# Kernel optimization log

Measured on AMD Instinct MI355X. Metric: run time of the kernel, lower is better.

Reference implementation:

```python
import math
import jax, jax.numpy as jnp
from jax import lax

D_MODEL = 1024
BATCH = 8
SEQ = 4096
DEPTH = 1
DEC_BATCH = 128
DEC_SEQ = 8
PAST_LEN = 16384

HEAD_DIM = 64
A_HEADS = 16
A_KV_HEADS = 4
A_GROUP = A_HEADS // A_KV_HEADS
A_WIDTH = A_HEADS * HEAD_DIM
KV_WIDTH = A_KV_HEADS * HEAD_DIM
WINDOW = 128
BLOCK = WINDOW
ATTN_SCALE = HEAD_DIM ** -0.5
N_BUCKETS = 32
MAX_DISTANCE = 128
B_HEADS = 16
B_WIDTH = B_HEADS * HEAD_DIM
DECAY_LORA = 64
A_LORA = 64
SHIFT_W = 3 * B_WIDTH + DECAY_LORA + A_LORA
GN_EPS = 64e-5
NORM_EPS = 1e-6
IN_SIZES = (A_WIDTH, KV_WIDTH, KV_WIDTH, A_WIDTH, SHIFT_W, B_WIDTH, D_MODEL, D_MODEL)
IN_COLS = 2 * A_WIDTH + 2 * KV_WIDTH + SHIFT_W + B_WIDTH + 2 * D_MODEL
SHIFT_SIZES = (B_WIDTH, B_WIDTH, B_WIDTH, DECAY_LORA, A_LORA)


def _split(p, sizes):
    out, start = [], 0
    for n in sizes:
        out.append(p[..., start:start + n])
        start += n
    return out


def rmsnorm(x, g):
    xf = x.astype(jnp.float32)
    y = xf * lax.rsqrt(jnp.mean(xf * xf, axis=-1, keepdims=True) + NORM_EPS)
    return (y * g.astype(jnp.float32)).astype(x.dtype)


def t5_bucket(dist):
    max_exact = N_BUCKETS // 2
    d = jnp.maximum(dist, 1).astype(jnp.float32)
    large = max_exact + (jnp.log(d / max_exact) / math.log(MAX_DISTANCE / max_exact)
                         * (N_BUCKETS - max_exact)).astype(jnp.int32)
    large = jnp.minimum(large, N_BUCKETS - 1)
    return jnp.where(dist < max_exact, dist, large)


def window_bias(rel_bias, q_pos, k_pos):
    dist = q_pos[:, None] - k_pos[None, :]
    valid = (dist >= 0) & (dist <= WINDOW)
    bias = rel_bias.astype(jnp.float32)[t5_bucket(jnp.maximum(dist, 0))]
    bias = jnp.moveaxis(bias, -1, 0).reshape(A_KV_HEADS, A_GROUP, q_pos.shape[0], k_pos.shape[0])
    return bias, valid


def sink_softmax(s, sinks):
    sk = sinks.astype(jnp.float32)[..., None]
    m = jnp.maximum(jnp.max(s, axis=-1), sk)
    p = jnp.exp(s - m[..., None])
    denom = jnp.sum(p, axis=-1) + jnp.exp(sk - m)
    return p / denom[..., None]


def swa_banded(q, k, v, rel_bias, sinks):
    Bn, T = q.shape[0], q.shape[1]
    nb = T // BLOCK
    qb = q.reshape(Bn, nb, BLOCK, A_KV_HEADS, A_GROUP, HEAD_DIM)
    kb = k.reshape(Bn, nb, BLOCK, A_KV_HEADS, HEAD_DIM)
    vb = v.reshape(Bn, nb, BLOCK, A_KV_HEADS, HEAD_DIM)
    kband = jnp.concatenate([jnp.concatenate([jnp.zeros_like(kb[:, :1]), kb[:, :-1]], 1), kb], 2)
    vband = jnp.concatenate([jnp.concatenate([jnp.zeros_like(vb[:, :1]), vb[:, :-1]], 1), vb], 2)
    k_pos = jnp.arange(2 * BLOCK)
    bias, valid = window_bias(rel_bias, BLOCK + jnp.arange(BLOCK), k_pos)
    no_prev = (jnp.arange(nb)[:, None, None] == 0) & (k_pos[None, None, :] < BLOCK)
    valid_b = valid[None] & ~no_prev

    def one_sequence(args):
        qs, ks, vs = args
        s = jnp.einsum('nqhgd,nkhd->nhgqk', qs, ks, preferred_element_type=jnp.float32) * ATTN_SCALE + bias
        s = jnp.where(valid_b[:, None, None], s, -jnp.inf)
        p = sink_softmax(s, sinks)
        return jnp.einsum('nhgqk,nkhd->nqhgd', p.astype(vs.dtype), vs)

    o = lax.map(one_sequence, (qb, kband, vband))
    return o.reshape(Bn, T, A_WIDTH)


def swa_with_buffer(q, k, v, k_buf, v_buf, rel_bias, sinks):
    Bn, S = q.shape[0], q.shape[1]
    L = k_buf.shape[1]
    kc = jnp.concatenate([k_buf.astype(k.dtype), k], 1)
    vc = jnp.concatenate([v_buf.astype(v.dtype), v], 1)
    bias, valid = window_bias(rel_bias, L + jnp.arange(S), jnp.arange(L + S))
    s = jnp.einsum('bqhgd,bkhd->bhgqk', q, kc, preferred_element_type=jnp.float32) * ATTN_SCALE + bias
    s = jnp.where(valid, s, -jnp.inf)
    p = sink_softmax(s, sinks)
    o = jnp.einsum('bhgqk,bkhd->bqhgd', p.astype(vc.dtype), vc)
    return o.reshape(Bn, S, A_WIDTH), kc[:, S:], vc[:, S:]


def wkv_scan(r, w, k, v, a, b, S0):
    xs = tuple(jnp.moveaxis(t, 1, 0) for t in (r, w, k, v, a, b))

    def step(S, inp):
        rt, wt, kt, vt, at, bt = inp
        sa = jnp.einsum('bhvk,bhk->bhv', S, at)
        S = S * wt[:, :, None, :] + sa[..., None] * bt[:, :, None, :] + vt[..., None] * kt[:, :, None, :]
        return S, jnp.einsum('bhvk,bhk->bhv', S, rt)

    S_T, ys = lax.scan(step, S0.astype(jnp.float32), xs)
    return jnp.moveaxis(ys, 0, 1), S_T


def rwkv_time_mix(ps, shift0, wkv0, mu, w0, w2, a0, a2, k_k, k_a, r_k, lnx_g, lnx_b):
    Bn, T, _ = ps.shape
    prev = jnp.concatenate([shift0[:, None].astype(ps.dtype), ps[:, :-1]], 1)
    z = ps + (prev - ps) * mu
    r, k, v, wl, al = _split(z, SHIFT_SIZES)
    w_raw = -jax.nn.softplus(-(w0 + jnp.tanh(wl) @ w2)) - 0.5
    decay = jnp.exp(-jnp.exp(w_raw.astype(jnp.float32)))
    a = jax.nn.sigmoid((a0 + al @ a2).astype(jnp.float32))

    def heads(t):
        return t.reshape(Bn, T, B_HEADS, HEAD_DIM).astype(jnp.float32)

    r, k, v, a, decay = heads(r), heads(k), heads(v), heads(a), heads(decay)
    kk = k * k_k.reshape(B_HEADS, HEAD_DIM).astype(jnp.float32)
    kk = kk / jnp.maximum(jnp.sqrt(jnp.sum(kk * kk, axis=-1, keepdims=True)), 1e-12)
    k = k * (1.0 + (a - 1.0) * k_a.reshape(B_HEADS, HEAD_DIM).astype(jnp.float32))
    y, wkv_T = wkv_scan(r, decay, k, v, -kk, kk * a, wkv0)
    mean = jnp.mean(y, axis=-1, keepdims=True)
    var = jnp.mean(jnp.square(y - mean), axis=-1, keepdims=True)
    y = (y - mean) * lax.rsqrt(var + GN_EPS) * lnx_g.reshape(B_HEADS, HEAD_DIM).astype(jnp.float32) \
        + lnx_b.reshape(B_HEADS, HEAD_DIM).astype(jnp.float32)
    y = y + jnp.sum(r * k * r_k.astype(jnp.float32), axis=-1, keepdims=True) * v
    return y.reshape(Bn, T, B_WIDTH).astype(ps.dtype), wkv_T


def mixer_layer(x, k_buf, v_buf, wkv0, shift0, rel_bias, norm_g, w_in, sinks, mu, w0, w2, a0, a2,
                k_k, k_a, r_k, lnx_g, lnx_b, w_out_a, w_out_b, w_o):
    Bn, T, _ = x.shape
    h = rmsnorm(x, norm_g)
    p = jnp.einsum('btd,dc->btc', h, w_in)
    q, k, v, ga, ps, gb, ma, mb = _split(p, IN_SIZES)
    q = q.reshape(Bn, T, A_KV_HEADS, A_GROUP, HEAD_DIM)
    k = k.reshape(Bn, T, A_KV_HEADS, HEAD_DIM)
    v = v.reshape(Bn, T, A_KV_HEADS, HEAD_DIM)
    sinks_g = sinks.reshape(A_KV_HEADS, A_GROUP)
    if k_buf is None:
        o = swa_banded(q, k, v, rel_bias, sinks_g)
        keep = min(WINDOW, T)
        new_k, new_v = k[:, T - keep:], v[:, T - keep:]
        shift0 = jnp.zeros((Bn, SHIFT_W), ps.dtype)
        wkv0 = jnp.zeros((Bn, B_HEADS, HEAD_DIM, HEAD_DIM), jnp.float32)
    else:
        o, new_k, new_v = swa_with_buffer(q, k, v, k_buf, v_buf, rel_bias, sinks_g)
    ya = jnp.einsum('btc,cd->btd', o * jax.nn.silu(ga), w_out_a)
    yb_raw, wkv_T = rwkv_time_mix(ps, shift0, wkv0, mu, w0, w2, a0, a2, k_k, k_a, r_k, lnx_g, lnx_b)
    yb = jnp.einsum('btc,cd->btd', yb_raw * jax.nn.silu(gb), w_out_b)
    merged = jax.nn.sigmoid(ma) * ya + jax.nn.sigmoid(mb) * yb
    out = x + jnp.einsum('btd,de->bte', merged, w_o)
    return out, new_k, new_v, wkv_T, ps[:, -1]


def setup_inputs(seed: int = 0) -> dict:
    key = jax.random.key(seed)
    ks = jax.random.split(key, 24)

    def nrm(k, shape, scale):
        return jax.random.normal(k, shape, jnp.float32) * scale

    win = min(WINDOW, PAST_LEN)
    return {
        "x_prompt": nrm(ks[0], (BATCH, SEQ, D_MODEL), 1.0),
        "x_sample": nrm(ks[1], (DEC_BATCH, DEC_SEQ, D_MODEL), 1.0),
        "cache_k_win": nrm(ks[2], (DEPTH, DEC_BATCH, win, A_KV_HEADS, HEAD_DIM), 1.0),
        "cache_v_win": nrm(ks[3], (DEPTH, DEC_BATCH, win, A_KV_HEADS, HEAD_DIM), 1.0),
        "state_wkv": nrm(ks[4], (DEPTH, DEC_BATCH, B_HEADS, HEAD_DIM, HEAD_DIM), 0.3),
        "state_shift": nrm(ks[5], (DEPTH, DEC_BATCH, SHIFT_W), 1.0),
        "rel_bias": nrm(ks[6], (N_BUCKETS, A_HEADS), 0.3),
        "norm_g": 1.0 + nrm(ks[7], (DEPTH, D_MODEL), 0.02),
        "w_in": nrm(ks[8], (DEPTH, D_MODEL, IN_COLS), D_MODEL ** -0.5),
        "attn_sinks": nrm(ks[9], (DEPTH, A_HEADS), 0.5),
        "shift_mu": jax.random.uniform(ks[10], (DEPTH, SHIFT_W), jnp.float32),
        "rwkv_w0": jax.random.uniform(ks[11], (DEPTH, B_WIDTH), jnp.float32, -4.0, 1.0),
        "rwkv_w2": nrm(ks[12], (DEPTH, DECAY_LORA, B_WIDTH), 0.1 * DECAY_LORA ** -0.5),
        "rwkv_a0": nrm(ks[13], (DEPTH, B_WIDTH), 0.3),
        "rwkv_a2": nrm(ks[14], (DEPTH, A_LORA, B_WIDTH), 0.1 * A_LORA ** -0.5),
        "rwkv_k_k": 0.85 + nrm(ks[15], (DEPTH, B_WIDTH), 0.05),
        "rwkv_k_a": 1.0 + nrm(ks[16], (DEPTH, B_WIDTH), 0.05),
        "rwkv_r_k": nrm(ks[17], (DEPTH, B_HEADS, HEAD_DIM), 0.1),
        "lnx_g": 1.0 + nrm(ks[18], (DEPTH, B_WIDTH), 0.02),
        "lnx_b": nrm(ks[19], (DEPTH, B_WIDTH), 0.02),
        "w_out_a": nrm(ks[20], (DEPTH, A_WIDTH, D_MODEL), A_WIDTH ** -0.5),
        "w_out_b": nrm(ks[21], (DEPTH, B_WIDTH, D_MODEL), B_WIDTH ** -0.5),
        "w_o": nrm(ks[22], (DEPTH, D_MODEL, D_MODEL), D_MODEL ** -0.5),
        "final_g": 1.0 + nrm(ks[23], (D_MODEL,), 0.02),
    }


def reference(x_prompt, x_sample, cache_k_win, cache_v_win, state_wkv, state_shift, rel_bias, norm_g,
              w_in, attn_sinks, shift_mu, rwkv_w0, rwkv_w2, rwkv_a0, rwkv_a2, rwkv_k_k, rwkv_k_a,
              rwkv_r_k, lnx_g, lnx_b, w_out_a, w_out_b, w_o, final_g):
    hp, hs = x_prompt, x_sample
    pk, pv, pw, psh, sk, sv, sw, ssh = [], [], [], [], [], [], [], []
    for l in range(DEPTH):
        lw = (norm_g[l], w_in[l], attn_sinks[l], shift_mu[l], rwkv_w0[l], rwkv_w2[l], rwkv_a0[l],
              rwkv_a2[l], rwkv_k_k[l], rwkv_k_a[l], rwkv_r_k[l], lnx_g[l], lnx_b[l],
              w_out_a[l], w_out_b[l], w_o[l])
        hp, k1, v1, s1, t1 = mixer_layer(hp, None, None, None, None, rel_bias, *lw)
        hs, k2, v2, s2, t2 = mixer_layer(hs, cache_k_win[l], cache_v_win[l], state_wkv[l],
                                         state_shift[l], rel_bias, *lw)
        pk.append(k1); pv.append(v1); pw.append(s1); psh.append(t1)
        sk.append(k2); sv.append(v2); sw.append(s2); ssh.append(t2)
    y_prompt = rmsnorm(hp, final_g)
    y_sample = rmsnorm(hs, final_g)
    prompt_k_win, prompt_v_win = jnp.stack(pk), jnp.stack(pv)
    prompt_wkv, prompt_shift = jnp.stack(pw), jnp.stack(psh)
    sample_k_win, sample_v_win = jnp.stack(sk), jnp.stack(sv)
    sample_wkv, sample_shift = jnp.stack(sw), jnp.stack(ssh)
    return (y_prompt, y_sample, prompt_k_win, prompt_v_win, prompt_wkv, prompt_shift,
            sample_k_win, sample_v_win, sample_wkv, sample_shift)
```

## Files before the change

### kernel.hip

```cpp
#include <hip/hip_runtime.h>
#include <cstdio>
#include <cstdint>
#include <cmath>
namespace pg8 {
#define PG8_LAS __attribute__((address_space(3)))
typedef unsigned short bf16_t;
typedef short bf16x8 __attribute__((ext_vector_type(8)));
typedef float f32x4 __attribute__((ext_vector_type(4)));
typedef unsigned u32x4 __attribute__((ext_vector_type(4)));
constexpr int BM = 256, BK = 64, HALF = 128, HTB = HALF * BK * 2  , STAGE_BYTES = 8 * HTB, NXCD = 8, WGM = 8;

__host__ __device__ __forceinline__ int lds_byte(int r, int c) { const int st = (r >> 4) * 2 + (c >> 5), rr = r & 15, cc = c & 31, ob = rr * 64 + cc * 2; return st * 1024 + (ob ^ (((ob >> 9) & 1) << 5)); }
__host__ __device__ __forceinline__ void stage_rc(int b, int& R, int& C) { const int st = b / 1024, sb = b % 1024, swz = sb ^ (((sb >> 9) & 1) << 5); R = (st >> 1) * 16 + swz / 64; C = (st & 1) * 32 + (swz % 64) / 2; }
__host__ __device__ __forceinline__ int perm32(int rho) { const int n = rho >> 4, i = rho & 15; return 8 * (i >> 2) + 4 * n + (i & 3); }

struct Unit { int pm, pn; };
struct Gemm { const bf16_t* A; const bf16_t* Bt; int M, N, K; };

struct StaticOrder {
    int nM, nN, nwg, G, c;
    __host__ __device__ void init(int M, int N, int G_, int c_) { nM = M / BM; nN = N / BM; nwg = nM * nN; G = G_; c = c_; }
    __host__ __device__ bool next(int i, Unit& u) const {
        const long L = (long)i * G + c; if (L >= nwg) return false;
        int wgid = (int)L; { const int q = nwg / NXCD, r = nwg % NXCD, xcd = wgid % NXCD, off = wgid / NXCD; wgid = (xcd < r ? xcd * (q + 1) : r * (q + 1) + (xcd - r) * q) + off; }
// ... 108 lines not shown
                    for (int n = 0; n < 2; ++n) acc[a][b][m][n] = (f32x4){0.f, 0.f, 0.f, 0.f};
        cur = nxt; cA = nA; cB = nB; ++ui;
        if constexpr (ALIGN_EPI) { if (wr == 1) PG8_BAR; }
    }
    PG8_WAIT_V(0);
    if constexpr (!ALIGN_EPI) { if (wr == 0) PG8_BAR; }
    PG8_BAR;
    if constexpr (Epi::AFTER_DRAIN) { E.fused(acc, cur, wr, wc, fr, fq, lds, wid, lane); S.done(cur); }
#undef PG8_SA
#undef PG8_SB
#undef PG8_STAGE
#undef PG8_LDA
#undef PG8_LDB
#undef PG8_MMA
#undef PG8_WAIT_V
#undef PG8_WAIT_L
#undef PG8_BAR
#undef PG8_SCHED
}
}

constexpr int DM = 1024, NBATCH = 8, SEQ = 4096, DECB = 128, DECS = 8;
constexpr int MP = NBATCH * SEQ, MS = DECB * DECS, MT = MP + MS;
constexpr int HD = 64, NH = 16, NKV = 4, WIN = 128, KVW = 256;
constexpr int SHW = 3200, INC = 8832;
constexpr int N1A = 2560, N1B = 6400, N1 = N1A + N1B;
constexpr float NORM_EPS = 1e-6f, GN_EPS = 64e-5f;

constexpr size_t O_Y = 0;
constexpr size_t O_PKW = (size_t)MT * DM;
constexpr size_t O_PVW = O_PKW + (size_t)NBATCH * WIN * KVW;
constexpr size_t O_PWKV = O_PVW + (size_t)NBATCH * WIN * KVW;
constexpr size_t O_PSH = O_PWKV + (size_t)NBATCH * NH * HD * HD;
constexpr size_t O_SKW = O_PSH + (size_t)NBATCH * SHW;
constexpr size_t O_SVW = O_SKW + (size_t)DECB * WIN * KVW;
constexpr size_t O_SWKV = O_SVW + (size_t)DECB * WIN * KVW;
constexpr size_t O_SSH = O_SWKV + (size_t)DECB * NH * HD * HD;
constexpr size_t O_END = O_SSH + (size_t)DECB * SHW;
static_assert(O_END == 52864000, "output size");

constexpr size_t MiB = 1u << 20;
constexpr size_t WS_CTL = 0, CTL_ZERO_BYTES = 1 * MiB;
constexpr size_t WS_SS = 512 * 1024;
constexpr size_t WS_ZROW = 900 * 1024;
constexpr size_t WS_SROW = 1 * MiB;
constexpr size_t WS_W1T = 2 * MiB;
constexpr size_t WS_WAT = 20 * MiB, WS_WBT = 22 * MiB, WS_WOT = 24 * MiB;
constexpr size_t WS_XN = 26 * MiB;
constexpr size_t WS_Q = 92 * MiB;
constexpr size_t WS_K = 158 * MiB;
constexpr size_t WS_V = WS_K + (size_t)MT * KVW * 2;
constexpr size_t WS_GA = 191 * MiB;
constexpr size_t WS_PS = 257 * MiB;
constexpr size_t WS_END = 464 * MiB;
static_assert(WS_W1T + (size_t)N1 * DM * 2 <= WS_WAT && WS_V + (size_t)MT * KVW * 2 <= WS_GA && WS_PS + (size_t)MT * SHW * 2 <= WS_END, "ws map");

constexpr int CW_BAR = 4096;

constexpr int RING_BYTES = 131072;
constexpr int LDSCTL_OFF = RING_BYTES, MISC_OFF = LDSCTL_OFF + 320, SMALL_OFF = LDSCTL_OFF + 1024;
constexpr int LDS_BYTES = 163840;
constexpr int NWAVES = 8, NTHR = 512;

#define GAS __attribute__((address_space(1)))
#define LAS __attribute__((address_space(3)))
typedef unsigned short bf16;
typedef unsigned v4u __attribute__((ext_vector_type(4)));
typedef unsigned v2u __attribute__((ext_vector_type(2)));
typedef float f32x4 __attribute__((ext_vector_type(4)));
typedef float f32x16 __attribute__((ext_vector_type(16)));
typedef short bf16x8 __attribute__((ext_vector_type(8)));
typedef GAS unsigned gu32;
#define RLX_AGENT __ATOMIC_RELAXED, __HIP_MEMORY_SCOPE_AGENT
#define LDS_WAIT() asm volatile("s_waitcnt lgkmcnt(0)" ::: "memory")
#define VM_WAIT() asm volatile("s_waitcnt vmcnt(0)" ::: "memory")
__device__ __forceinline__ unsigned f2bf(float f) { unsigned u = __builtin_bit_cast(unsigned, f); return (u + 0x7fffu + ((u >> 16) & 1u)) >> 16; }
__device__ __forceinline__ unsigned pk2(float lo, float hi) { return f2bf(lo) | (f2bf(hi) << 16); }
__device__ __forceinline__ float bflo(unsigned u) { return __builtin_bit_cast(float, u << 16); }
__device__ __forceinline__ float bfhi(unsigned u) { return __builtin_bit_cast(float, u & 0xffff0000u); }
__device__ __forceinline__ float sigmoidf_(float x) { return __builtin_amdgcn_rcpf(1.0f + __expf(-x)); }

#define XB_TMO      128
#define XB_XCNT(j)  (256  + 64 * (j))
#define XB_XSUB(j)  (1280 + 64 * (j))
#define XB_XGEN(j)  (2304 + 64 * (j))
#define XB_TOP      3328
#define XB_TOPGEN   3392
#define XCD_BAR_WORDS 3456
#define XB_SPIN_CAP (1u << 23)
__device__ __forceinline__ unsigned xb_ld(unsigned* p)              { return __hip_atomic_load(p, __ATOMIC_RELAXED, __HIP_MEMORY_SCOPE_AGENT); }
__device__ __forceinline__ unsigned xb_add(unsigned* p, unsigned v) { return __hip_atomic_fetch_add(p, v, __ATOMIC_RELAXED, __HIP_MEMORY_SCOPE_AGENT); }
__device__ __forceinline__ unsigned xb_xcc_id() { return (unsigned)__builtin_amdgcn_s_getreg((3 << 11) | 20) & 0xFu; }
#define XB_SPIN(cond, bar) do { unsigned _sp = 0; while (cond) { __builtin_amdgcn_s_sleep(1); \
    if ((++_sp & 255u) == 0u) { if (xb_ld(&(bar)[XB_TMO])) break; if (_sp > XB_SPIN_CAP) { atomicAdd(&(bar)[XB_TMO], 1u); break; } } } } while (0)
struct XcdBarrier { unsigned* bar; unsigned x; volatile LAS unsigned* st; };
__device__ __forceinline__ XcdBarrier xcd_barrier_post(unsigned* bar, volatile LAS unsigned* st) {
    XcdBarrier b; b.bar = bar; b.x = xb_xcc_id(); b.st = st;
    if (threadIdx.x == 0) (void)xb_add(&bar[XB_XCNT(b.x)], 1u);
    return b;
}
__device__ __forceinline__ void xcd_barrier_complete(unsigned* bar, unsigned x, unsigned& nloc, unsigned& nx) {
    const unsigned G = gridDim.x * gridDim.y * gridDim.z;
    unsigned sum, cnt, mine, sp = 0u;
    for (;;) {
        sum = 0u; cnt = 0u; mine = 0u;
#pragma unroll
        for (unsigned j = 0; j < 16; ++j) { const unsigned c = xb_ld(&bar[XB_XCNT(j)]); sum += c; cnt += (c > 0u) ? 1u : 0u; mine = (j == x) ? c : mine; }
// ... 51 lines not shown
__device__ __forceinline__ void p0_transpose_item(const float* W, int ldw, int srccol0, int K, bf16* WT, int dstrow0, LAS float* scr, int kb, int lane) {
    const int k0 = 64 * kb;
    if (srccol0 >= 0) {
#pragma unroll 8
        for (int i = 0; i < 32; ++i) { const int kk = 2 * i + (lane >> 5); scr[kk * 33 + (lane & 31)] = W[(size_t)(k0 + kk) * ldw + srccol0 + (lane & 31)]; }
    }
    LDS_WAIT(); asm volatile("" ::: "memory");
    const int c = lane & 7;
#pragma unroll
    for (int j = 0; j < 4; ++j) { const int n = (lane >> 3) + 8 * j; const LAS float* s = scr + (8 * c) * 33 + n;
        v4u o = (v4u){0u, 0u, 0u, 0u};
        if (srccol0 >= 0) { o.x = pk2(s[0 * 33], s[1 * 33]); o.y = pk2(s[2 * 33], s[3 * 33]); o.z = pk2(s[4 * 33], s[5 * 33]); o.w = pk2(s[6 * 33], s[7 * 33]); }
        *(GAS v4u*)(WT + (size_t)(dstrow0 + n) * K + k0 + 8 * c) = o; }
    LDS_WAIT(); asm volatile("" ::: "memory");
}
__device__ __forceinline__ void rms_row_to_bf16(const float* xrow, const float* g, bf16* orow, int lane) {
    const GAS f32x4* xr = (const GAS f32x4*)xrow + lane; const GAS f32x4* gr = (const GAS f32x4*)g + lane;
    f32x4 v[4]; float s = 0.f;
#pragma unroll
    for (int j = 0; j < 4; ++j) { v[j] = xr[64 * j]; s += (v[j].x * v[j].x + v[j].y * v[j].y) + (v[j].z * v[j].z + v[j].w * v[j].w); }
    const float sc = 1.0f / sqrtf(wave_sum(s) * (1.f / DM) + NORM_EPS);
    GAS v2u* o8 = (GAS v2u*)orow + lane;
#pragma unroll
    for (int j = 0; j < 4; ++j) { const f32x4 gv = gr[64 * j]; v2u o; o.x = pk2(v[j].x * sc * gv.x, v[j].y * sc * gv.y); o.y = pk2(v[j].z * sc * gv.z, v[j].w * sc * gv.w); o8[64 * j] = o; }
}
__device__ __forceinline__ void p0_prologue(const Frame& F, const Args& AR) {
    const int lane = lane_id();
    LAS float* scr = (LAS float*)(F.lds + F.wave * 16384);
    const int gw = F.vcu * NWAVES + F.wave, NGW = F.G * NWAVES;
    constexpr int I_1 = 16 * (N1 / 32), I_S = 16 * 32, NITEMS = I_1 + 3 * I_S;
    bf16* W1T = (bf16*)(F.ws + WS_W1T);
    for (int it = gw; it < NITEMS; it += NGW) {
        int r = it;
        if (r < I_1) { const int kb = r / (N1 / 32), nb = r % (N1 / 32), n0 = 32 * nb;
            const int src = n0 < 5760 ? n0 : (n0 < 5888 ? -1 : n0 - 128);
            p0_transpose_item(AR.in[I_WIN], INC, src, DM, W1T, n0, scr, kb, lane); continue; }
        r -= I_1;
        const int which = r / I_S; r -= which * I_S;
        const float* W = which == 0 ? AR.in[I_WOA] : (which == 1 ? AR.in[I_WOB] : AR.in[I_WO]);
        bf16* WT = (bf16*)(F.ws + (which == 0 ? WS_WAT : (which == 1 ? WS_WBT : WS_WOT)));
        p0_transpose_item(W, DM, 32 * (r % 32), DM, WT, 32 * (r % 32), scr, r / 32, lane);
    }
    { bf16* SR = (bf16*)(F.ws + WS_SROW); const float* ss = AR.in[I_SSHIFT];
      for (int i = gw * 64 + lane; i < DECB * SHW / 4; i += NGW * 64) { const f32x4 v = *(const f32x4*)(ss + (size_t)i * 4); v2u w; w.x = pk2(v.x, v.y); w.y = pk2(v.z, v.w); *(v2u*)(SR + (size_t)i * 4) = w; } }
    bf16* XN = (bf16*)(F.ws + WS_XN);
    for (int m = gw; m < MT; m += NGW) {
        const float* xr = m < MP ? AR.in[I_XP] + (size_t)m * DM : AR.in[I_XS] + (size_t)(m - MP) * DM;
        rms_row_to_bf16(xr, AR.in[I_NORMG], XN + (size_t)m * DM, lane);
    }
}

struct EpiG1 {
    static constexpr bool PERM = true, AFTER_DRAIN = false;
    int part; unsigned char* ws; float* out;
    __device__ __forceinline__ void operator()(const f32x4 (&acc)[2][2][4][2], const pg8::Unit& u, int wr, int wc, int fr, int fq) const {
        bf16* dst; int ld, act = 0, valid = 256, side = 0;
        const int pn = u.pn;
        if (part == 0) {
            if (pn < 4) { dst = (bf16*)(ws + WS_Q) + pn * 256; ld = DM; }
            else if (pn == 4) { dst = (bf16*)(ws + WS_K); ld = KVW; side = 1; }
            else if (pn == 5) { dst = (bf16*)(ws + WS_V); ld = KVW; side = 2; }
            else { dst = (bf16*)(ws + WS_GA) + (pn - 6) * 256; ld = DM; act = 1; }
        } else {
            if (pn < 13) { dst = (bf16*)(ws + WS_PS) + pn * 256; ld = SHW; side = 3; if (pn == 12) valid = 128; }
            else if (pn < 17) { dst = (bf16*)(ws + WS_GA) + (pn - 13) * 256; ld = DM; act = 1; }
            else if (pn < 21) { dst = (bf16*)out + (pn - 17) * 256; ld = DM; act = 2; }
            else { dst = (bf16*)out + (size_t)MT * DM + (pn - 21) * 256; ld = DM; act = 2; }
        }
        const int rt0 = wr * 64 + fr, cit0 = wc * 32 + 8 * fq;
#pragma unroll
        for (int ai = 0; ai < 2; ++ai)
#pragma unroll
            for (int m = 0; m < 4; ++m) { bf16* rowp = dst + (size_t)(u.pm * 256 + rt0 + ai * 128 + m * 16) * ld + cit0;
#pragma unroll
                for (int bj = 0; bj < 2; ++bj) { if (bj * 128 >= valid) continue;
                    f32x4 v0 = acc[ai][bj][m][0], v1 = acc[ai][bj][m][1];
                    if (act) {
#pragma unroll
                        for (int e = 0; e < 4; ++e) { const float s0 = sigmoidf_(v0[e]), s1 = sigmoidf_(v1[e]); v0[e] = act == 1 ? v0[e] * s0 : s0; v1[e] = act == 1 ? v1[e] * s1 : s1; }
                    }
                    pg8::u32x4 w; w.x = pg8::cvt_pk_bf16(v0[0], v0[1]); w.y = pg8::cvt_pk_bf16(v0[2], v0[3]); w.z = pg8::cvt_pk_bf16(v1[0], v1[1]); w.w = pg8::cvt_pk_bf16(v1[2], v1[3]);
                    *(pg8::u32x4*)(rowp + bj * 128) = w; } }
        int r0 = rt0, c0 = cit0;
        if (side) asm volatile("" : "+v"(r0), "+v"(c0));
        if (side == 1 || side == 2) {
            if (u.pm < 128) {
                if ((u.pm & 15) == 15) { float* base = out + (side == 1 ? O_PKW : O_PVW) + (size_t)(u.pm >> 4) * WIN * KVW;
#pragma unroll
                    for (int m = 0; m < 4; ++m) { float* rp = base + (size_t)(r0 + m * 16) * KVW + c0;
#pragma unroll
                        for (int bj = 0; bj < 2; ++bj)
#pragma unroll
                            for (int n = 0; n < 2; ++n) *(f32x4*)(rp + bj * 128 + 4 * n) = acc[1][bj][m][n]; } }
            } else { float* base = out + (side == 1 ? O_SKW : O_SVW);
#pragma unroll
                for (int ai = 0; ai < 2; ++ai)
#pragma unroll
                    for (int m = 0; m < 4; ++m) { const int rs = (u.pm - 128) * 256 + r0 + ai * 128 + m * 16; float* rp = base + ((size_t)(rs >> 3) * WIN + 120 + (rs & 7)) * KVW + c0;
#pragma unroll
                        for (int bj = 0; bj < 2; ++bj)
#pragma unroll
                            for (int n = 0; n < 2; ++n) *(f32x4*)(rp + bj * 128 + 4 * n) = acc[ai][bj][m][n]; }
            }
        } else if (side == 3) {
            if (u.pm < 128) {
                if ((u.pm & 15) == 15 && wr == 1 && fr == 15) { float* rp = out + O_PSH + (size_t)(u.pm >> 4) * SHW + pn * 256 + c0;
#pragma unroll
                    for (int bj = 0; bj < 2; ++bj) { if (bj * 128 >= valid) continue;
#pragma unroll
                        for (int n = 0; n < 2; ++n) *(f32x4*)(rp + bj * 128 + 4 * n) = acc[1][bj][3][n]; } }
// ... 117 lines not shown
__device__ __forceinline__ void attn_unit(const Frame& F, const Args& AR, int unit, bf16* OB_) {
    LAS unsigned char* KL = F.lds; LAS unsigned char* VT = F.lds + AT_VT_OFF; LAS float* BT = (LAS float*)(F.lds + AT_BT_OFF);
    const bf16* Kb = (const bf16*)(F.ws + WS_K); const bf16* Vb = (const bf16*)(F.ws + WS_V);
    const int tid = F.wave * 64 + lane_id();
    __syncthreads();
    int b, kvh, n = 0;
    const bool sample = unit >= 1024;
    if (!sample) {
        kvh = unit & 3; n = (unit >> 2) & 31; b = unit >> 7;
        const int t0 = (n - 1) * 128;
#pragma unroll
        for (int it = 0; it < 4; ++it) { const int c = it * NTHR + tid, key = c >> 3, part = c & 7, tok = t0 + key; v4u val = (v4u){0u, 0u, 0u, 0u};
            if (tok >= 0) val = *(const v4u*)(Kb + (size_t)(b * SEQ + tok) * KVW + kvh * HD + part * 8);
            *(LAS v4u*)(KL + key * AT_KP + part * 16) = val; }
#pragma unroll
        for (int it = 0; it < 4; ++it) { const int c = it * NTHR + tid, key = c & 255, part = c >> 8, tok = t0 + key; v4u val = (v4u){0u, 0u, 0u, 0u};
            if (tok >= 0) val = *(const v4u*)(Vb + (size_t)(b * SEQ + tok) * KVW + kvh * HD + part * 8);
            LAS bf16* vt = (LAS bf16*)(VT + (part * 8) * AT_VP + key * 2);
            vt[0 * (AT_VP / 2)] = (bf16)val.x; vt[1 * (AT_VP / 2)] = (bf16)(val.x >> 16); vt[2 * (AT_VP / 2)] = (bf16)val.y; vt[3 * (AT_VP / 2)] = (bf16)(val.y >> 16);
            vt[4 * (AT_VP / 2)] = (bf16)val.z; vt[5 * (AT_VP / 2)] = (bf16)(val.z >> 16); vt[6 * (AT_VP / 2)] = (bf16)val.w; vt[7 * (AT_VP / 2)] = (bf16)(val.w >> 16); }
    } else {
        const int su = unit - 1024; kvh = su & 3; b = su >> 2;
        for (int c = tid; c < 160 * 8; c += NTHR) {
            { const int key = c >> 3, part = c & 7; v4u val = (v4u){0u, 0u, 0u, 0u};
              if (key < 128) { const float* src = AR.in[I_CK] + ((size_t)(b * WIN + key) * NKV + kvh) * HD + part * 8; const f32x4 a = *(const f32x4*)src, bb = *(const f32x4*)(src + 4);
                  val.x = pk2(a.x, a.y); val.y = pk2(a.z, a.w); val.z = pk2(bb.x, bb.y); val.w = pk2(bb.z, bb.w);
                  if (key >= 8) { float* d = F.out + O_SKW + ((size_t)(b * WIN + key - 8) * NKV + kvh) * HD + part * 8; *(f32x4*)d = a; *(f32x4*)(d + 4) = bb; } }
              else if (key < 136) val = *(const v4u*)(Kb + (size_t)(MP + b * DECS + key - 128) * KVW + kvh * HD + part * 8);
              *(LAS v4u*)(KL + key * AT_KP + part * 16) = val; }
            { const int key = c % 160, part = c / 160; v4u val = (v4u){0u, 0u, 0u, 0u};
              if (key < 128) { const float* src = AR.in[I_CV] + ((size_t)(b * WIN + key) * NKV + kvh) * HD + part * 8; const f32x4 a = *(const f32x4*)src, bb = *(const f32x4*)(src + 4);
                  val.x = pk2(a.x, a.y); val.y = pk2(a.z, a.w); val.z = pk2(bb.x, bb.y); val.w = pk2(bb.z, bb.w);
                  if (key >= 8) { float* d = F.out + O_SVW + ((size_t)(b * WIN + key - 8) * NKV + kvh) * HD + part * 8; *(f32x4*)d = a; *(f32x4*)(d + 4) = bb; } }
              else if (key < 136) val = *(const v4u*)(Vb + (size_t)(MP + b * DECS + key - 128) * KVW + kvh * HD + part * 8);
              LAS bf16* vt = (LAS bf16*)(VT + (part * 8) * AT_VP + key * 2);
              vt[0 * (AT_VP / 2)] = (bf16)val.x; vt[1 * (AT_VP / 2)] = (bf16)(val.x >> 16); vt[2 * (AT_VP / 2)] = (bf16)val.y; vt[3 * (AT_VP / 2)] = (bf16)(val.y >> 16);
              vt[4 * (AT_VP / 2)] = (bf16)val.z; vt[5 * (AT_VP / 2)] = (bf16)(val.z >> 16); vt[6 * (AT_VP / 2)] = (bf16)val.w; vt[7 * (AT_VP / 2)] = (bf16)(val.w >> 16); }
        }
    }
    for (int idx = tid; idx < 4 * 192; idx += NTHR) { const int g = idx / 192, d = idx - g * 192 - 32; BT[idx] = (d >= 0 && d <= 128) ? AR.in[I_RELB][(int)T5B[d] * NH + kvh * 4 + g] : -INFINITY; }
    __syncthreads();
    if (!sample) { for (int task = F.wave; task < 16; task += NWAVES) attn_task<0>(F, AR, OB_, b, kvh, n, task >> 2, task & 3); }
    else if (F.wave == 0) attn_task<1>(F, AR, OB_, b, kvh, 0, 0, 0);
}

namespace s3 {
constexpr int P68 = 136, P36 = 72;
constexpr int W2T = 0, A2T = W2T + 64 * P68, PAR = A2T + 64 * P68, YT = PAR + 12 * 256  , XCH = YT + 2 * 4608  , GCRK = XCH + 1280  , SCR = GCRK + 12 * 384;
constexpr int RM0 = 0, RM1 = 2304, IMGV = 4608, IMG2 = 9216, SCRW = 13824;
constexpr int END = SCR + 6 * SCRW;
static_assert(END <= RING_BYTES && (YT % 16) == 0 && (SCR % 16) == 0, "scan LDS map");
constexpr int R_R2 = 0, R_Y02 = 4096, R_G = 8192, R_H = 16384, R_V = 24576, R_GC = 28672, R_RK = 28928, R_SIZE = 29184, RING = 12;
constexpr size_t RING_BYTES_WG = (size_t)RING * R_SIZE;
static_assert(128 * RING_BYTES_WG <= 66 * MiB && 64 * RING_BYTES_WG <= 33 * MiB, "record rings: prompt workgroups in the XN region, sample workgroups in the K/V region");
}
typedef float f32x2_t __attribute__((ext_vector_type(2))); typedef __bf16 bf16x2_t __attribute__((ext_vector_type(2)));
__device__ __forceinline__ unsigned cvtpk(float lo, float hi) { f32x2_t v = {lo, hi}; bf16x2_t b = __builtin_convertvector(v, bf16x2_t); return __builtin_bit_cast(unsigned, b); }
__device__ __forceinline__ bf16x8 frag_nat(LAS const unsigned char* base, int pitch, int row, int col0) {
    LAS const unsigned char* p = base + row * pitch + col0 * 2; const v2u a = *(LAS const v2u*)p, b = *(LAS const v2u*)(p + 8);
    v4u w; w.x = a.x; w.y = a.y; w.z = b.x; w.w = b.y; return __builtin_bit_cast(bf16x8, w); }
__device__ __forceinline__ bf16x8 frag_perm(LAS const unsigned char* base, int pitch, int row, int c0, int hi) {
    LAS const unsigned char* p = base + row * pitch + (c0 + 4 * hi) * 2; const v2u a = *(LAS const v2u*)p, b = *(LAS const v2u*)(p + 16);
    v4u w; w.x = a.x; w.y = a.y; w.z = b.x; w.w = b.y; return __builtin_bit_cast(bf16x8, w); }
__device__ __forceinline__ bf16x8 pk8(const f32x16& x, int s) {
    v4u w; w.x = cvtpk(x[8 * s + 0], x[8 * s + 1]); w.y = cvtpk(x[8 * s + 2], x[8 * s + 3]); w.z = cvtpk(x[8 * s + 4], x[8 * s + 5]); w.w = cvtpk(x[8 * s + 6], x[8 * s + 7]); return __builtin_bit_cast(bf16x8, w); }
__device__ __forceinline__ bf16x8 pk8f(const float* x) { v4u w; w.x = cvtpk(x[0], x[1]); w.y = cvtpk(x[2], x[3]); w.z = cvtpk(x[4], x[5]); w.w = cvtpk(x[6], x[7]); return __builtin_bit_cast(bf16x8, w); }
__device__ __forceinline__ void store_rm(LAS unsigned char* base, int pitch, const f32x16& x, int q, int hi) {
#pragma unroll
    for (int r = 0; r < 16; r += 2) { const unsigned w = cvtpk(x[r], x[r + 1]);
        *(LAS bf16*)(base + crow(r, hi) * pitch + 2 * q) = (bf16)w; *(LAS bf16*)(base + crow(r + 1, hi) * pitch + 2 * q) = (bf16)(w >> 16); }
}
__device__ __forceinline__ void store16bf(unsigned char* p, const f32x16& x) {
    v4u a, b; a.x = cvtpk(x[0], x[1]); a.y = cvtpk(x[2], x[3]); a.z = cvtpk(x[4], x[5]); a.w = cvtpk(x[6], x[7]); b.x = cvtpk(x[8], x[9]); b.y = cvtpk(x[10], x[11]); b.z = cvtpk(x[12], x[13]); b.w = cvtpk(x[14], x[15]);
    *(v4u*)p = a; *(v4u*)(p + 16) = b; }
__device__ __forceinline__ f32x16 load16bf(const unsigned char* p) {
    const v4u a = *(const v4u*)p, b = *(const v4u*)(p + 16);
    return (f32x16){bflo(a.x), bfhi(a.x), bflo(a.y), bfhi(a.y), bflo(a.z), bfhi(a.z), bflo(a.w), bfhi(a.w), bflo(b.x), bfhi(b.x), bflo(b.y), bfhi(b.y), bflo(b.z), bfhi(b.z), bflo(b.w), bfhi(b.w)}; }
#define MFMA32(a, b, c) __builtin_amdgcn_mfma_f32_32x32x16_bf16((a), (b), (c), 0, 0, 0)
#define ZERO16 ((f32x16){0.f, 0.f, 0.f, 0.f, 0.f, 0.f, 0.f, 0.f, 0.f, 0.f, 0.f, 0.f, 0.f, 0.f, 0.f, 0.f})
#define DPPV(x, ctrl, rowmask) __builtin_bit_cast(float, __builtin_amdgcn_update_dpp(0, __builtin_bit_cast(int, (x)), (ctrl), (rowmask), 0xF, true))
__device__ __forceinline__ float tanh_fast(float x) { return 1.0f - 2.0f * __builtin_amdgcn_rcpf(__expf(2.0f * x) + 1.0f); }
__device__ __forceinline__ float xhalf_sum(float x) { return x + __shfl_xor(x, 32); }

__device__ __forceinline__ void s1_stage(LAS unsigned char* stg, const bf16* PS, size_t row0, const bf16* vrow, int col0, int nrows, int lane) {
    v4u x[5];
#pragma unroll
    for (int i = 0; i < 5; ++i) { const int p = lane + 64 * i; int row = p >> 3; const int piece = p & 7; if (row > nrows) row = nrows;
        const bf16* rp = (row == 0 && vrow) ? vrow : PS + (row0 + row - 1) * SHW;
        if (i < 4 || lane < 8) x[i] = *(const v4u*)(rp + col0 + piece * 8); }
#pragma unroll
    for (int i = 0; i < 5; ++i) { const int p = lane + 64 * i; const int row = p >> 3, piece = p & 7;
        if (i < 4 || lane < 8) { LAS unsigned char* d = stg + row * 136 + piece * 16; *(LAS v2u*)d = (v2u){x[i].x, x[i].y}; *(LAS v2u*)(d + 8) = (v2u){x[i].z, x[i].w}; } }
}
__device__ __forceinline__ f32x4 s1_z4(LAS const unsigned char* stg, int t, int off, f32x4 mu, bool act) {
    const v2u cu = *(LAS const v2u*)(stg + (t + 1) * 136 + off), pu = *(LAS const v2u*)(stg + t * 136 + off);
    const f32x4 cur = {bflo(cu.x), bfhi(cu.x), bflo(cu.y), bfhi(cu.y)}, prv = {bflo(pu.x), bfhi(pu.x), bflo(pu.y), bfhi(pu.y)};
    f32x4 z = cur + (prv - cur) * mu;
    if (!act) z = (f32x4){0.f, 0.f, 0.f, 0.f};
    return z;
}

__device__ __forceinline__ void s1_chunk(const Args& AR, LAS unsigned char* L, LAS unsigned char* scr, unsigned char* rec, LAS float* gcrk, const bf16* PS, size_t row0, const bf16* vrow  , int h, int ntok, int lane_) {
    int lane = lane_; asm volatile("" : "+v"(lane));
    const int t = lane & 31, hh = lane >> 5;
    const bool act = t < ntok;
    LAS unsigned char* stg = scr + s3::RM0;
    float lw[32]; unsigned asgp[16];
// ... 226 lines not shown
        for (int r = 0; r < 16; ++r) YT[crow(r, hi) * 36 + q] = Y[r];
    }
    {
        const int t = q, hh = hi;
        float y[16]; float s1 = 0.f, s2 = 0.f;
#pragma unroll
        for (int u = 0; u < 4; ++u) { const f32x4 v = *(LAS const f32x4*)(YT + t * 36 + 8 * u + 4 * hh); y[4 * u] = v.x; y[4 * u + 1] = v.y; y[4 * u + 2] = v.z; y[4 * u + 3] = v.w;
            s1 += (v.x + v.y) + (v.z + v.w); s2 += (v.x * v.x + v.y * v.y) + (v.z * v.z + v.w * v.w); }
        s1 = xhalf_sum(s1); s2 = xhalf_sum(s2);
        volatile LAS float* XCH = (volatile LAS float*)(L + s3::XCH);
        volatile LAS unsigned* FLG = (volatile LAS unsigned*)(L + s3::XCH + 1024);
        const int par = cnt & 1;
        if (hh == 0) { XCH[((par * 2 + vt) * 32 + t) * 2] = s1; XCH[((par * 2 + vt) * 32 + t) * 2 + 1] = s2; }
        asm volatile("s_waitcnt lgkmcnt(0)" ::: "memory");
        if (lane == 0) FLG[vt] = cnt + 1u;
        { unsigned spin = 0; while (FLG[vt ^ 1] < cnt + 1u) { __builtin_amdgcn_s_sleep(1); if (++spin > (1u << 22)) break; } }
        asm volatile("" ::: "memory");
        const float o1 = XCH[((par * 2 + (vt ^ 1)) * 32 + t) * 2], o2 = XCH[((par * 2 + (vt ^ 1)) * 32 + t) * 2 + 1];
        const float mean = (s1 + o1) * (1.0f / 64.0f), var = fmaxf((s2 + o2) * (1.0f / 64.0f) - mean * mean, 0.f);
        const float rstd = 1.0f / sqrtf(var + GN_EPS);
        const float rk = gcrk[64 + t];
        if (q < ntok) {
#pragma unroll
            for (int e = 0; e < 2; ++e) { const v4u vv = Vp[e];
                const float vf[8] = {bflo(vv.x), bfhi(vv.x), bflo(vv.y), bfhi(vv.y), bflo(vv.z), bfhi(vv.z), bflo(vv.w), bfhi(vv.w)};
#pragma unroll
                for (int e2 = 0; e2 < 2; ++e2) { const int u = 2 * e + e2, chb = 32 * vt + 8 * u + 4 * hh;
                    const f32x4 lg = *(LAS const f32x4*)(L + s3::PAR + 5 * 256 + chb * 4), lb = *(LAS const f32x4*)(L + s3::PAR + 6 * 256 + chb * 4);
                    const float gt[4] = {bflo(gv[u].x), bfhi(gv[u].x), bflo(gv[u].y), bfhi(gv[u].y)};
                    float o[4];
#pragma unroll
                    for (int j = 0; j < 4; ++j) o[j] = ((y[4 * u + j] - mean) * rstd * lg[j] + lb[j] + rk * vf[4 * e2 + j]) * gt[j];
                    v2u w; w.x = cvtpk(o[0], o[1]); w.y = cvtpk(o[2], o[3]); *(v2u*)(op + 8 * u) = w; } }
        }
    }
#pragma unroll
    for (int mt = 0; mt < 2; ++mt) { f32x16 acc = unpack16(Ha[mt], Hb[mt]);
#pragma unroll
        for (int g = 0; g < 4; ++g) { const f32x4 gc = *(LAS const f32x4*)(gcrk + 32 * mt + 8 * g + 4 * hi);
            acc[4 * g + 0] += gc.x * ST[mt][4 * g + 0]; acc[4 * g + 1] += gc.y * ST[mt][4 * g + 1]; acc[4 * g + 2] += gc.z * ST[mt][4 * g + 2]; acc[4 * g + 3] += gc.w * ST[mt][4 * g + 3]; }
#pragma unroll
        for (int kp = 0; kp < 2; ++kp) { acc = MFMA32(Gp[mt][kp][0], Sb[kp][0], acc); acc = MFMA32(Gp[mt][kp][1], Sb[kp][1], acc); }
        ST[mt] = acc; }
}

__device__ __forceinline__ void scan_wg(const Frame& F, const Args& AR, int w, bf16* OB_, unsigned& s2cnt) {
    LAS unsigned char* L = F.lds;
    int lane = lane_id(); asm volatile("" : "+v"(lane));
    const int wave = F.wave, tid = wave * 64 + lane;
    const bool sample = w >= 128;
    const int h = sample ? ((w - 128) * 32) >> 7 : (w & 15);
    const int nch = sample ? 1 : SEQ / 32, nitems = sample ? 32 : nch, ntok = sample ? DECS : 32;
    const bf16* PS = (const bf16*)(F.ws + WS_PS); const bf16* GB = (const bf16*)(F.ws + WS_GA);
    unsigned char* ring = F.ws + (sample ? WS_K + (size_t)(w - 128) * s3::RING_BYTES_WG : WS_XN + (size_t)w * s3::RING_BYTES_WG);
    __syncthreads();
    if (tid < 2) ((LAS unsigned*)(L + s3::XCH + 1024))[tid] = 0u;
    {
        const int j = tid >> 3, cb = (tid & 7) * 8;
        const float* p = AR.in[I_W2] + (size_t)j * DM + h * HD + cb; const f32x4 a0 = *(const f32x4*)p, a1 = *(const f32x4*)(p + 4);
        const float* p2 = AR.in[I_A2] + (size_t)j * DM + h * HD + cb; const f32x4 b0 = *(const f32x4*)p2, b1 = *(const f32x4*)(p2 + 4);
        const float wv[8] = {a0.x, a0.y, a0.z, a0.w, a1.x, a1.y, a1.z, a1.w}, av[8] = {b0.x, b0.y, b0.z, b0.w, b1.x, b1.y, b1.z, b1.w};
#pragma unroll
        for (int i = 0; i < 8; ++i) { *(LAS bf16*)(L + s3::W2T + (cb + i) * s3::P68 + 2 * j) = (bf16)cvtpk(wv[i], 0.f); *(LAS bf16*)(L + s3::A2T + (cb + i) * s3::P68 + 2 * j) = (bf16)cvtpk(av[i], 0.f); }
        for (int idx = tid; idx < 12 * 64; idx += NTHR) { const int arr = idx >> 6, c = idx & 63; const float* src;
            switch (arr) { case 0: src = AR.in[I_W0] + h * HD; break; case 1: src = AR.in[I_A0] + h * HD; break; case 2: src = AR.in[I_KK] + h * HD; break; case 3: src = AR.in[I_KA] + h * HD; break;
                case 4: src = AR.in[I_RK] + h * HD; break; case 5: src = AR.in[I_LNG] + h * HD; break; case 6: src = AR.in[I_LNB] + h * HD; break;
                case 7: src = AR.in[I_MU] + h * HD; break; case 8: src = AR.in[I_MU] + 1024 + h * HD; break; case 9: src = AR.in[I_MU] + 2048 + h * HD; break; case 10: src = AR.in[I_MU] + 3072; break; default: src = AR.in[I_MU] + 3136; break; }
            ((LAS float*)(L + s3::PAR))[idx] = src[c]; }
    }
    __syncthreads();
    const int nb = (nitems + 5) / 6;
    for (int j = 0; j <= nb; ++j) {
        int ln = lane; asm volatile("" : "+v"(ln));
        if (wave < 6) {
            const int item = 6 * j + wave;
            if (item < nitems) {
                int b, c; if (sample) { b = ((w - 128) * 32 + item) & 127; c = 0; } else { b = w >> 4; c = item; }
                const size_t row0 = sample ? (size_t)MP + (size_t)b * DECS : (size_t)b * SEQ + (size_t)c * 32;
                s1_chunk(AR, L, L + s3::SCR + wave * s3::SCRW, ring + (size_t)(item % s3::RING) * s3::R_SIZE, (LAS float*)(L + s3::GCRK) + (item % s3::RING) * 96, PS, row0, c == 0 ? (sample ? (const bf16*)(F.ws + WS_SROW) + (size_t)b * SHW : (const bf16*)(F.ws + WS_ZROW)) : nullptr, h, ntok, ln);
            }
        } else if (j >= 1) {
            const int vt = wave - 6;
            LAS f32x4* STS = (LAS f32x4*)(L + SMALL_OFF) + vt * 512 + ln;
            f32x16 ST[2];
#pragma unroll
            for (int a = 0; a < 2; ++a)
#pragma unroll
                for (int g = 0; g < 4; ++g) { const f32x4 x = STS[(a * 4 + g) * 64]; ST[a][4 * g + 0] = x.x; ST[a][4 * g + 1] = x.y; ST[a][4 * g + 2] = x.z; ST[a][4 * g + 3] = x.w; }
            const int i0 = 6 * (j - 1);
            for (int i = 0; i < 6; ++i) { const int item = i0 + i; if (item >= nitems) break;
                int b, c; if (sample) { b = ((w - 128) * 32 + item) & 127; c = 0; } else { b = w >> 4; c = item; }
                const size_t row0 = sample ? (size_t)MP + (size_t)b * DECS : (size_t)b * SEQ + (size_t)c * 32;
                const int q = ln & 31, hi = ln >> 5;
                if (c == 0) {
#pragma unroll
                    for (int kt = 0; kt < 2; ++kt) { ST[kt] = ZERO16;
                        if (sample) { const float* sp = AR.in[I_SWKV] + ((size_t)(b * NH + h) * HD + 32 * vt + q) * HD + 32 * kt + 4 * hi;
#pragma unroll
                            for (int g = 0; g < 4; ++g) { const f32x4 x = *(const f32x4*)(sp + 8 * g); ST[kt][4 * g + 0] = x.x; ST[kt][4 * g + 1] = x.y; ST[kt][4 * g + 2] = x.z; ST[kt][4 * g + 3] = x.w; } } }
                }
                S2Pre cur; s2_prefetch(cur, ring + (size_t)(item % s3::RING) * s3::R_SIZE, vt, ln);
                s2_chunk(L, ring + (size_t)(item % s3::RING) * s3::R_SIZE, cur, (LAS const float*)(L + s3::GCRK) + (item % s3::RING) * 96, ST, GB, OB_, row0, h, ntok, vt, (unsigned)item, ln);
                if (c == nch - 1) {
                    float* dp = F.out + (sample ? O_SWKV : O_PWKV) + (size_t)(b * NH + h) * HD * HD;
#pragma unroll
                    for (int kt = 0; kt < 2; ++kt)
#pragma unroll
// ... 2 lines not shown
            }
#pragma unroll
            for (int a = 0; a < 2; ++a)
#pragma unroll
                for (int g = 0; g < 4; ++g) STS[(a * 4 + g) * 64] = (f32x4){ST[a][4 * g + 0], ST[a][4 * g + 1], ST[a][4 * g + 2], ST[a][4 * g + 3]};
        }
        asm volatile("s_waitcnt vmcnt(0)" ::: "memory");
        __syncthreads();
    }
}
__device__ __forceinline__ void final_norm(const Frame& F, const Args& AR, float* dst) {
    const int gw = F.vcu * NWAVES + F.wave, NGW = F.G * NWAVES;
    const float* ss = (const float*)(F.ws + WS_SS); const int lane = lane_id(); const GAS f32x4* gr = (const GAS f32x4*)AR.in[I_FING] + lane;
    for (int m = gw; m < MT; m += NGW) {
        const float sc = 1.0f / sqrtf(ss[m] * (1.f / DM) + NORM_EPS);
        GAS f32x4* xr = (GAS f32x4*)(F.out + (size_t)m * DM) + lane;
        GAS f32x4* yr = (GAS f32x4*)(dst + (size_t)m * DM) + lane;
#pragma unroll
        for (int j = 0; j < 4; ++j) { const f32x4 v = xr[64 * j], g = gr[64 * j]; yr[64 * j] = v * sc * g; }
    }
}

#ifndef MK_PER_PHASE
#define MK_PER_PHASE 0
#endif
constexpr int N_PHASES = 9;
__global__ void __launch_bounds__(NTHR, 2) hybrid_fwd(Args args) {
    extern __shared__ __attribute__((aligned(16))) unsigned char lds[];
    Frame F;
    F.lds = (LAS unsigned char*)lds;
    F.wave = __builtin_amdgcn_readfirstlane(threadIdx.x >> 6);
    F.G = gridDim.x; { const int bx = blockIdx.x; F.vcu = (F.G % 8 == 0) ? (bx % 8) * (F.G / 8) + bx / 8 : bx; }
    F.out = args.out; F.ws = args.ws;
    volatile LAS unsigned* MISC = (volatile LAS unsigned*)(F.lds + MISC_OFF);
    for (int u = threadIdx.x; u < (LDS_BYTES - LDSCTL_OFF) / 4; u += NTHR) ((LAS unsigned*)(F.lds + LDSCTL_OFF))[u] = 0u;
    __syncthreads();
    XcdBarrier bar; bar.bar = (unsigned*)(F.ws + WS_CTL) + CW_BAR; bar.x = 0; bar.st = nullptr;
    if (!MK_PER_PHASE) bar = xcd_barrier_post((unsigned*)(F.ws + WS_CTL) + CW_BAR, MISC + 8);
    const int lo = args.ph_lo, hi = args.ph_hi;
#ifndef DUP
#define DUP 0
#endif
#define REP(k) for (int rep_ = ((DUP >> (k)) & 1) ? 0 : 1; rep_ < 2; ++rep_)
#ifndef PHMASK
#define PHMASK 0x1ff
#endif
#define IN(k) ((((PHMASK) >> (k)) & 1) && lo <= (k) && (k) < hi)
#define SEAM(k) do { if (IN(k) && IN((k) + 1)) xcd_barrier(bar); } while (0)

    if (IN(0)) { REP(0) p0_prologue(F, args); }
    SEAM(0);
    if (IN(1)) {
        pg8::Gemm g{(const bf16*)(F.ws + WS_XN), (const bf16*)(F.ws + WS_W1T), MT, N1A, DM}; pg8::StaticOrder S; S.init(MT, N1A, F.G, (int)blockIdx.x);
        EpiG1 E{0, F.ws, F.out};
        REP(1) pg8::gemm_phase<EpiG1, pg8::StaticOrder, true, true>(F.lds, g, S, E);
    }
    SEAM(1);
    if (IN(2)) { REP(2) { bf16* ob = (bf16*)(F.ws + (rep_ ? WS_Q : WS_PS)); for (int u = F.vcu; u < 1024 + 512; u += F.G) attn_unit(F, args, u, ob); } }
    SEAM(2);
    if (IN(3)) {
        pg8::Gemm g{(const bf16*)(F.ws + WS_XN), (const bf16*)(F.ws + WS_W1T) + (size_t)N1A * DM, MT, N1B, DM}; pg8::StaticOrder S; S.init(MT, N1B, F.G, (int)blockIdx.x);
        EpiG1 E{1, F.ws, F.out};
        REP(3) pg8::gemm_phase<EpiG1, pg8::StaticOrder, true, true>(F.lds, g, S, E);
    }
    SEAM(3);
    if (IN(4)) { unsigned s2cnt = 0;
        if ((int)blockIdx.x < 192 || F.G < 256) { REP(4) { bf16* ob = (bf16*)(F.ws + (rep_ ? WS_GA : WS_PS + (size_t)MT * SHW * 2 - (size_t)MT * DM * 2)); for (int w = (int)blockIdx.x; w < 192; w += F.G) scan_wg(F, args, w, ob, s2cnt); } }
        if (F.G >= 256 ? (int)blockIdx.x >= 192 : true) {
            const int gg = F.G >= 256 ? F.G - 192 : F.G, cc = F.G >= 256 ? (int)blockIdx.x - 192 : (int)blockIdx.x;
            pg8::Gemm g{(const bf16*)(F.ws + WS_Q), (const bf16*)(F.ws + WS_WAT), MT, DM, DM}; pg8::StaticOrder S; S.init(MT, DM, gg, cc);
            EpiGate E{0, (const bf16*)F.out, nullptr, (bf16*)F.out};
            REP(5) pg8::gemm_phase<EpiGate, pg8::StaticOrder, true, true>(F.lds, g, S, E);
        } }
    SEAM(4);
    if (IN(6)) {
        pg8::Gemm g{(const bf16*)(F.ws + WS_GA), (const bf16*)(F.ws + WS_WBT), MT, DM, DM}; pg8::StaticOrder S; S.init(MT, DM, F.G, (int)blockIdx.x);
        EpiGate E{1, (const bf16*)F.out + (size_t)MT * DM, (const bf16*)F.out, (bf16*)(F.ws + WS_XN)};
        REP(6) pg8::gemm_phase<EpiGate, pg8::StaticOrder, true, true>(F.lds, g, S, E);
    }
    SEAM(6);
    if (IN(7)) {
        pg8::Gemm g{(const bf16*)(F.ws + WS_XN), (const bf16*)(F.ws + WS_WOT), MT, DM, DM}; pg8::StaticOrder S; S.init(MT, DM, F.G, (int)blockIdx.x);
        REP(7) { EpiOut E{args.in[I_XP], args.in[I_XS], F.out, (float*)(F.ws + WS_SS + (rep_ ? 0 : 192 * 1024))};
        pg8::gemm_phase<EpiOut, pg8::StaticOrder, true, true>(F.lds, g, S, E); }
    }
    SEAM(7);
    if (IN(8)) { REP(8) final_norm(F, args, rep_ ? F.out : (float*)(F.ws + WS_PS)); }
#undef IN
#undef SEAM
}

extern "C" void kernel_launch(void* const* d_in, const int* in_sizes, int n_in, void* d_out, int out_size, void* d_ws, size_t ws_size, hipStream_t stream) {
    static int grid = 0;
    if (grid == 0) {
        if (n_in != 24 || (size_t)out_size != O_END || ws_size < WS_END) { fprintf(stderr, "kernel_launch: unexpected sizes: n_in %d out %d ws %zu (need %zu)\n", n_in, out_size, ws_size, (size_t)WS_END); grid = -1; return; }
        int dev = 0, cus = 0;
        if (hipGetDevice(&dev) != hipSuccess || hipDeviceGetAttribute(&cus, hipDeviceAttributeMultiprocessorCount, dev) != hipSuccess) { grid = -1; return; }
        if (hipFuncSetAttribute((const void*)hybrid_fwd, hipFuncAttributeMaxDynamicSharedMemorySize, LDS_BYTES) != hipSuccess) { fprintf(stderr, "kernel_launch: hipFuncSetAttribute failed\n"); grid = -1; return; }
        int per_cu = 0;
        if (hipOccupancyMaxActiveBlocksPerMultiprocessor(&per_cu, (const void*)hybrid_fwd, NTHR, LDS_BYTES) != hipSuccess || per_cu < 1) fprintf(stderr, "kernel_launch: occupancy query says %d\n", per_cu);
        (void)hipGetLastError();
        grid = cus;
    }
    if (grid < 0) return;
    (void)hipMemsetAsync((char*)d_ws + WS_CTL, 0, CTL_ZERO_BYTES, stream);
    Args a{};
    for (int i = 0; i < 24; ++i) a.in[i] = (const float*)d_in[i];
    a.out = (float*)d_out; a.ws = (unsigned char*)d_ws;
#if MK_PER_PHASE
    for (int p = 0; p < N_PHASES; ++p) { a.ph_lo = p; a.ph_hi = p + 1; hipLaunchKernelGGL(hybrid_fwd, dim3(grid), dim3(NTHR), LDS_BYTES, stream, a); }
#else
    a.ph_lo = 0; a.ph_hi = N_PHASES; hipLaunchKernelGGL(hybrid_fwd, dim3(grid), dim3(NTHR), LDS_BYTES, stream, a);
#endif
}
```

Before: 1.691 ms.

## Defer merge-gate projections to overlap with RWKV scan phase

```diff
diff --git a/kernel.hip b/kernel.hip
--- a/kernel.hip
+++ b/kernel.hip
@@ -184,7 +184,8 @@
 constexpr size_t WS_V = WS_K + (size_t)MT * KVW * 2;
 constexpr size_t WS_GA = 191 * MiB;
 constexpr size_t WS_PS = 257 * MiB;
-constexpr size_t WS_END = 464 * MiB;
+constexpr size_t WS_RING = 464 * MiB;
+constexpr size_t WS_END = 512 * MiB;
 static_assert(WS_W1T + (size_t)N1 * DM * 2 <= WS_WAT && WS_V + (size_t)MT * KVW * 2 <= WS_GA && WS_PS + (size_t)MT * SHW * 2 <= WS_END, "ws map");
 
 constexpr int CW_BAR = 4096;
@@ -342,10 +343,10 @@
 
 struct EpiG1 {
     static constexpr bool PERM = true, AFTER_DRAIN = false;
-    int part; unsigned char* ws; float* out;
+    int part; unsigned char* ws; float* out; int pn_off;
     __device__ __forceinline__ void operator()(const f32x4 (&acc)[2][2][4][2], const pg8::Unit& u, int wr, int wc, int fr, int fq) const {
         bf16* dst; int ld, act = 0, valid = 256, side = 0;
-        const int pn = u.pn;
+        const int pn = u.pn + pn_off;
         if (part == 0) {
             if (pn < 4) { dst = (bf16*)(ws + WS_Q) + pn * 256; ld = DM; }
             else if (pn == 4) { dst = (bf16*)(ws + WS_K); ld = KVW; side = 1; }
@@ -569,7 +570,7 @@
 static_assert(END <= RING_BYTES && (YT % 16) == 0 && (SCR % 16) == 0, "scan LDS map");
 constexpr int R_R2 = 0, R_Y02 = 4096, R_G = 8192, R_H = 16384, R_V = 24576, R_GC = 28672, R_RK = 28928, R_SIZE = 29184, RING = 12;
 constexpr size_t RING_BYTES_WG = (size_t)RING * R_SIZE;
-static_assert(128 * RING_BYTES_WG <= 66 * MiB && 64 * RING_BYTES_WG <= 33 * MiB, "record rings: prompt workgroups in the XN region, sample workgroups in the K/V region");
+static_assert(128 * RING_BYTES_WG <= 48 * MiB && 64 * RING_BYTES_WG <= 33 * MiB, "record rings: prompt workgroups at WS_RING, sample workgroups in the K/V region");
 }
 typedef float f32x2_t __attribute__((ext_vector_type(2))); typedef __bf16 bf16x2_t __attribute__((ext_vector_type(2)));
 __device__ __forceinline__ unsigned cvtpk(float lo, float hi) { f32x2_t v = {lo, hi}; bf16x2_t b = __builtin_convertvector(v, bf16x2_t); return __builtin_bit_cast(unsigned, b); }
@@ -902,7 +903,7 @@
     const int h = sample ? ((w - 128) * 32) >> 7 : (w & 15);
     const int nch = sample ? 1 : SEQ / 32, nitems = sample ? 32 : nch, ntok = sample ? DECS : 32;
     const bf16* PS = (const bf16*)(F.ws + WS_PS); const bf16* GB = (const bf16*)(F.ws + WS_GA);
-    unsigned char* ring = F.ws + (sample ? WS_K + (size_t)(w - 128) * s3::RING_BYTES_WG : WS_XN + (size_t)w * s3::RING_BYTES_WG);
+    unsigned char* ring = F.ws + (sample ? WS_K + (size_t)(w - 128) * s3::RING_BYTES_WG : WS_RING + (size_t)w * s3::RING_BYTES_WG);
     __syncthreads();
     if (tid < 2) ((LAS unsigned*)(L + s3::XCH + 1024))[tid] = 0u;
     {
@@ -1011,25 +1012,29 @@
     SEAM(0);
     if (IN(1)) {
         pg8::Gemm g{(const bf16*)(F.ws + WS_XN), (const bf16*)(F.ws + WS_W1T), MT, N1A, DM}; pg8::StaticOrder S; S.init(MT, N1A, F.G, (int)blockIdx.x);
-        EpiG1 E{0, F.ws, F.out};
+        EpiG1 E{0, F.ws, F.out, 0};
         REP(1) pg8::gemm_phase<EpiG1, pg8::StaticOrder, true, true>(F.lds, g, S, E);
     }
     SEAM(1);
     if (IN(2)) { REP(2) { bf16* ob = (bf16*)(F.ws + (rep_ ? WS_Q : WS_PS)); for (int u = F.vcu; u < 1024 + 512; u += F.G) attn_unit(F, args, u, ob); } }
     SEAM(2);
     if (IN(3)) {
-        pg8::Gemm g{(const bf16*)(F.ws + WS_XN), (const bf16*)(F.ws + WS_W1T) + (size_t)N1A * DM, MT, N1B, DM}; pg8::StaticOrder S; S.init(MT, N1B, F.G, (int)blockIdx.x);
-        EpiG1 E{1, F.ws, F.out};
+        pg8::Gemm g{(const bf16*)(F.ws + WS_XN), (const bf16*)(F.ws + WS_W1T) + (size_t)N1A * DM, MT, 17 * 256, DM}; pg8::StaticOrder S; S.init(MT, 17 * 256, F.G, (int)blockIdx.x);
+        EpiG1 E{1, F.ws, F.out, 0};
         REP(3) pg8::gemm_phase<EpiG1, pg8::StaticOrder, true, true>(F.lds, g, S, E);
     }
     SEAM(3);
-    if (IN(4)) { unsigned s2cnt = 0;
-        if ((int)blockIdx.x < 192 || F.G < 256) { REP(4) { bf16* ob = (bf16*)(F.ws + (rep_ ? WS_GA : WS_PS + (size_t)MT * SHW * 2 - (size_t)MT * DM * 2)); for (int w = (int)blockIdx.x; w < 192; w += F.G) scan_wg(F, args, w, ob, s2cnt); } }
-        if (F.G >= 256 ? (int)blockIdx.x >= 192 : true) {
-            const int gg = F.G >= 256 ? F.G - 192 : F.G, cc = F.G >= 256 ? (int)blockIdx.x - 192 : (int)blockIdx.x;
-            pg8::Gemm g{(const bf16*)(F.ws + WS_Q), (const bf16*)(F.ws + WS_WAT), MT, DM, DM}; pg8::StaticOrder S; S.init(MT, DM, gg, cc);
-            EpiGate E{0, (const bf16*)F.out, nullptr, (bf16*)F.out};
-            REP(5) pg8::gemm_phase<EpiGate, pg8::StaticOrder, true, true>(F.lds, g, S, E);
+    if (IN(4)) { unsigned s2cnt = 0; const int bx = (int)blockIdx.x;
+        REP(4) { bf16* ob = (bf16*)(F.ws + (rep_ ? WS_GA : WS_PS + (size_t)MT * SHW * 2 - (size_t)MT * DM * 2)); for (int w = bx; w < 192; w += F.G) scan_wg(F, args, w, ob, s2cnt); }
+        if (F.G >= 256 ? bx >= 128 : true) {
+            const int gg = F.G >= 256 ? F.G - 128 : F.G, cc = F.G >= 256 ? bx - 128 : bx;
+            pg8::StaticOrder S; S.init(MT, DM, gg, cc);
+            { pg8::Gemm g{(const bf16*)(F.ws + WS_XN), (const bf16*)(F.ws + WS_W1T) + (size_t)6912 * DM, MT, DM, DM}; EpiG1 E{1, F.ws, F.out, 17};
+              pg8::gemm_phase<EpiG1, pg8::StaticOrder, true, true>(F.lds, g, S, E); }
+            { pg8::Gemm g{(const bf16*)(F.ws + WS_Q), (const bf16*)(F.ws + WS_WAT), MT, DM, DM}; EpiGate E{0, (const bf16*)F.out, nullptr, (bf16*)F.out};
+              REP(5) pg8::gemm_phase<EpiGate, pg8::StaticOrder, true, true>(F.lds, g, S, E); }
+            { pg8::Gemm g{(const bf16*)(F.ws + WS_XN), (const bf16*)(F.ws + WS_W1T) + (size_t)7936 * DM, MT, DM, DM}; EpiG1 E{1, F.ws, F.out, 21};
+              pg8::gemm_phase<EpiG1, pg8::StaticOrder, true, true>(F.lds, g, S, E); }
         } }
     SEAM(4);
     if (IN(6)) {
```

After: 1.656 ms. 2.1% less time.
